# Kernel tuning notes

Hardware: AMD Instinct MI355X
Metric: run time of the kernel (lower is better)

The kernel has to match this reference:

```python
import jax
import jax.numpy as jnp
from jax import lax

D_MODEL = 1024
BATCH = 8
SEQ = 4096
DEPTH = 4

GRID_W = 64
CTX_LEN = 256
N_MIXERS = 2
EXPAND = 2
D_INNER = EXPAND * D_MODEL
RW_HEAD = 64
RW_HEADS = D_INNER // RW_HEAD
R_DECAY = 64
R_AAA = 64
R_MV = 32
HG_DK = 128
HG_HEADS = D_INNER // HG_DK
HG_DV = D_INNER // HG_HEADS
CHUNK = 64
N_RW = (DEPTH + 1) // 2
N_HG = DEPTH // 2
NORM_EPS = 1e-6
LN_X_EPS = 64e-5


def _rmsnorm(x, g):
    xf = x.astype(jnp.float32)
    y = xf * lax.rsqrt(jnp.mean(xf * xf, axis=-1, keepdims=True) + NORM_EPS)
    return (y * g.astype(jnp.float32)).astype(x.dtype)


def _heads(t, n_heads):
    return t.reshape(t.shape[0], t.shape[1], n_heads, t.shape[2] // n_heads)


def _qshift_grid(h, rows):
    b, s, d = h.shape
    q = d // 4
    g = jnp.pad(h.reshape(b, rows, GRID_W, d), ((0, 0), (1, 1), (1, 1), (0, 0)))
    left = g[:, 1:-1, :-2, :q]
    right = g[:, 1:-1, 2:, q:2 * q]
    up = g[:, :-2, 1:-1, 2 * q:3 * q]
    down = g[:, 2:, 1:-1, 3 * q:]
    return jnp.concatenate([left, right, up, down], axis=-1).reshape(b, s, d)


def _shift_seq(h):
    half = h.shape[-1] // 2
    prev = jnp.pad(h[:, :-1, :half], ((0, 0), (1, 0), (0, 0)))
    nxt = jnp.pad(h[:, 1:, half:], ((0, 0), (0, 1), (0, 0)))
    return jnp.concatenate([prev, nxt], axis=-1)


def _rwkv7_features(h, hs, mix, proj, w0, w1, w2, a0, a1, a2, k_k, k_a, v_res, v_first):
    f32 = jnp.float32
    xx = hs - h
    xr, xw, xk, xv, xa, xg = [h + xx * mix[n] for n in range(6)]
    r = xr @ proj[0]
    k = xk @ proj[1]
    v = xv @ proj[2]
    z = jax.nn.silu(xg @ proj[3])
    v_raw = v
    if v_res is not None:
        v0, v1, v2 = v_res
        v = v + (v_first - v) * jax.nn.sigmoid(v0 + (xv @ v1) @ v2)
    kk = _heads(k * k_k, RW_HEADS).astype(f32)
    kk = kk * lax.rsqrt(jnp.maximum(jnp.sum(kk * kk, axis=-1, keepdims=True), 1e-24))
    dirs = []
    for d in range(2):
        u = (w0[d] + jnp.tanh(xw @ w1[d]) @ w2[d]).astype(f32)
        log_w = -jnp.exp(-jax.nn.softplus(-u) - 0.5)
        a = jax.nn.sigmoid((a0[d] + (xa @ a1[d]) @ a2[d]).astype(f32))
        k_d = k.astype(f32) * (1.0 + (a - 1.0) * k_a.astype(f32))
        dirs.append((_heads(log_w, RW_HEADS), _heads(a, RW_HEADS), _heads(k_d, RW_HEADS)))
    return (_heads(r, RW_HEADS).astype(f32), _heads(v, RW_HEADS).astype(f32), z, kk, dirs, v_raw)


def _rwkv7_scan(r, log_w, k, v, kk, a, s0, reverse, emit):
    def step(s, xs):
        w_t, k_t, v_t, kk_t, a_t = xs[:5]
        sa = jnp.einsum('bhvk,bhk->bhv', s, -kk_t)
        s = (s * jnp.exp(w_t)[:, :, None, :] + sa[..., None] * (kk_t * a_t)[:, :, None, :]
             + v_t[..., None] * k_t[:, :, None, :])
        y = jnp.einsum('bhvk,bhk->bhv', s, xs[5]) if emit else None
        return s, y
    xs = (log_w, k, v, kk, a) + ((r,) if emit else ())
    s_last, ys = lax.scan(step, s0, tuple(jnp.moveaxis(t, 1, 0) for t in xs), reverse=reverse)
    return (jnp.moveaxis(ys, 0, 1) if emit else None), s_last


def _rwkv7_out(ys, feats, r_k, ln_w, ln_b, w_o):
    r, v, z, _, dirs, _ = feats
    y = ys[0] + ys[1]
    mu = jnp.mean(y, axis=-1, keepdims=True)
    var = jnp.mean(jnp.square(y - mu), axis=-1, keepdims=True)
    y = (y - mu) * lax.rsqrt(var + LN_X_EPS)
    rk = r_k.astype(jnp.float32).reshape(RW_HEADS, RW_HEAD)
    bonus = sum(jnp.sum(r * kd * rk, axis=-1, keepdims=True) for (_, _, kd) in dirs) * v
    b, t = y.shape[:2]
    y = (y.reshape(b, t, D_INNER) * ln_w.astype(jnp.float32) + ln_b.astype(jnp.float32)
         + bonus.reshape(b, t, D_INNER))
    return (y.astype(z.dtype) * z) @ w_o


def _rwkv7_mixer(h_lat, h_ctx, rows, p, v_res, vf_lat, vf_ctx, ctx_out):
    mix, proj, w_o, w0, w1, w2, a0, a1, a2, k_k, k_a, r_k, ln_w, ln_b = p
    shared = (mix, proj, w0, w1, w2, a0, a1, a2, k_k, k_a, v_res)
    f_ctx = _rwkv7_features(h_ctx, _shift_seq(h_ctx), *shared, vf_ctx)
    f_lat = _rwkv7_features(h_lat, _qshift_grid(h_lat, rows), *shared, vf_lat)
    s0 = jnp.zeros((h_lat.shape[0], RW_HEADS, RW_HEAD, RW_HEAD), jnp.float32)

    def run(f, s_init, emit):
        r, v, _, kk, dirs, _ = f
        outs = [_rwkv7_scan(r, lw, kd, v, kk, a, s_init[d], d == 1, emit)
                for d, (lw, a, kd) in enumerate(dirs)]
        return [o[0] for o in outs], [o[1] for o in outs]

    ys_ctx, s_ctx = run(f_ctx, (s0, s0), ctx_out)
    ys_lat, _ = run(f_lat, s_ctx, True)
    y_lat = _rwkv7_out(ys_lat, f_lat, r_k, ln_w, ln_b, w_o)
    y_ctx = _rwkv7_out(ys_ctx, f_ctx, r_k, ln_w, ln_b, w_o) if ctx_out else None
    return y_lat, y_ctx, f_lat[5], f_ctx[5]


def _hgrn2_features(h, w_in, lb):
    f32 = jnp.float32
    q, f_fwd, f_bwd, i, g = jnp.split(h @ w_in, 5, axis=-1)
    lb = lb.astype(f32)
    dirs = []
    for fl in (f_fwd, f_bwd):
        f = lb + (1.0 - lb) * jax.nn.sigmoid(fl.astype(f32))
        dirs.append((_heads(1.0 - f, HG_HEADS), _heads(jnp.log(f), HG_HEADS)))
    return (_heads(jax.nn.silu(q), HG_HEADS).astype(f32), _heads(i, HG_HEADS).astype(f32), g, dirs)


def _to_chunks(t):
    b, s, h, d = t.shape
    return t.reshape(b, s // CHUNK, CHUNK, h, d).transpose(1, 0, 3, 2, 4)


def _hgrn2_chunk_scan(q, k, v, log_f, s0):
    mask = jnp.tril(jnp.ones((CHUNK, CHUNK), dtype=bool))[:, :, None]

    def step(s, xs):
        q_c, k_c, v_c, lf_c = xs
        cum = jnp.cumsum(lf_c, axis=2)
        diff = jnp.where(mask, cum[:, :, :, None, :] - cum[:, :, None, :, :], -jnp.inf)
        att = jnp.einsum('bhtk,bhsk,bhtsk->bhts', q_c, k_c, jnp.exp(diff))
        y = (jnp.einsum('bhts,bhsv->bhtv', att, v_c)
             + jnp.einsum('bhtk,bhkv->bhtv', q_c * jnp.exp(cum), s))
        last = cum[:, :, -1:, :]
        s = (jnp.exp(last[:, :, 0, :])[..., None] * s
             + jnp.einsum('bhsk,bhsv->bhkv', k_c * jnp.exp(last - cum), v_c))
        return s, y

    s_last, ys = lax.scan(step, s0, tuple(_to_chunks(t) for t in (q, k, v, log_f)))
    nc, b, h, c, d = ys.shape
    return ys.transpose(1, 0, 3, 2, 4).reshape(b, nc * c, h, d), s_last


def _hgrn2_final_state(k, v, log_f):
    cum = jnp.cumsum(log_f, axis=1)
    return jnp.einsum('bthk,bthv->bhkv', k * jnp.exp(cum[:, -1:] - cum), v)


def _hgrn2_out(y, g, gn, w_o):
    y = y * lax.rsqrt(jnp.mean(y * y, axis=-1, keepdims=True) + NORM_EPS) * gn.astype(jnp.float32)
    b, t = y.shape[:2]
    return (y.reshape(b, t, D_INNER).astype(g.dtype) * jax.nn.silu(g)) @ w_o


def _hgrn2_mixer(h_lat, h_ctx, w_in, w_o, gn, lb, ctx_out):
    rev = lambda t: t[:, ::-1]
    q_c, i_c, g_c, dirs_c = _hgrn2_features(h_ctx, w_in, lb)
    q_l, i_l, g_l, dirs_l = _hgrn2_features(h_lat, w_in, lb)
    (k_cf, lf_cf), (k_cb, lf_cb) = dirs_c
    (k_lf, lf_lf), (k_lb, lf_lb) = dirs_l
    if ctx_out:
        s0 = jnp.zeros((h_ctx.shape[0], HG_HEADS, HG_DK, HG_DV), jnp.float32)
        yc_f, s_f = _hgrn2_chunk_scan(q_c, k_cf, i_c, lf_cf, s0)
        yc_b, s_b = _hgrn2_chunk_scan(rev(q_c), rev(k_cb), rev(i_c), rev(lf_cb), s0)
        y_ctx = _hgrn2_out(yc_f + rev(yc_b), g_c, gn, w_o)
    else:
        s_f = _hgrn2_final_state(k_cf, i_c, lf_cf)
        s_b = _hgrn2_final_state(rev(k_cb), rev(i_c), rev(lf_cb))
        y_ctx = None
    yl_f, _ = _hgrn2_chunk_scan(q_l, k_lf, i_l, lf_lf, s_f)
    yl_b, _ = _hgrn2_chunk_scan(rev(q_l), rev(k_lb), rev(i_l), rev(lf_lb), s_b)
    y_lat = _hgrn2_out(yl_f + rev(yl_b), g_l, gn, w_o)
    return y_lat, y_ctx


def setup_inputs(seed: int = 0) -> dict:
    key = jax.random.key(seed)
    ks = iter(jax.random.split(key, 40))
    nrm = lambda shape, scale: scale * jax.random.normal(next(ks), shape, jnp.float32)
    D, DI = D_MODEL, D_INNER
    ramp = (jnp.arange(DI, dtype=jnp.float32) / (DI - 1)) ** 0.9
    return {
        "x": nrm((BATCH, SEQ, D), 1.0),
        "c": nrm((BATCH, D), 1.0),
        "ctx": nrm((BATCH, CTX_LEN, D), 1.0),
        "c_ctx": nrm((D,), 1.0),
        "mod_w": nrm((DEPTH, D, 3 * D), D ** -0.5),
        "mod_b": nrm((DEPTH, 3 * D), 0.01),
        "pre_g": 1.0 + nrm((DEPTH, D), 0.05),
        "post_g": 1.0 + nrm((DEPTH, D), 0.05),
        "rw_mix": jax.random.uniform(next(ks), (N_RW, 6, D), jnp.float32),
        "rw_proj": nrm((N_RW, 4, D, DI), D ** -0.5),
        "rw_wo": nrm((N_RW, DI, D), DI ** -0.5),
        "rw_w0": -6.0 + 5.0 * ramp + nrm((N_RW, 2, DI), 0.1),
        "rw_w1": nrm((N_RW, 2, D, R_DECAY), D ** -0.5),
        "rw_w2": nrm((N_RW, 2, R_DECAY, DI), 0.5 * R_DECAY ** -0.5),
        "rw_a0": nrm((N_RW, 2, DI), 0.1),
        "rw_a1": nrm((N_RW, 2, D, R_AAA), D ** -0.5),
        "rw_a2": nrm((N_RW, 2, R_AAA, DI), R_AAA ** -0.5),
        "rw_v0": nrm((N_RW - 1, DI), 0.1),
        "rw_v1": nrm((N_RW - 1, D, R_MV), D ** -0.5),
        "rw_v2": nrm((N_RW - 1, R_MV, DI), R_MV ** -0.5),
        "rw_kk": 0.85 + nrm((N_RW, DI), 0.05),
        "rw_ka": 1.0 + nrm((N_RW, DI), 0.05),
        "rw_rk": nrm((N_RW, DI), 0.1),
        "rw_lnw": 1.0 + nrm((N_RW, DI), 0.05),
        "rw_lnb": nrm((N_RW, DI), 0.01),
        "hg_win": nrm((N_HG, D, 5 * DI), D ** -0.5),
        "hg_wo": nrm((N_HG, DI, D), DI ** -0.5),
        "hg_gn": 1.0 + nrm((N_HG, HG_DV), 0.05),
        "hg_lb": nrm((DEPTH, DI), 0.1),
    }


def reference(x, c, ctx, c_ctx, mod_w, mod_b, pre_g, post_g, rw_mix, rw_proj, rw_wo, rw_w0, rw_w1,
              rw_w2, rw_a0, rw_a1, rw_a2, rw_v0, rw_v1, rw_v2, rw_kk, rw_ka, rw_rk, rw_lnw, rw_lnb,
              hg_win, hg_wo, hg_gn, hg_lb):
    rows = x.shape[1] // GRID_W
    sc = jax.nn.silu(c)
    scc = jax.nn.silu(c_ctx)
    p_lb = jax.nn.softmax(hg_lb.astype(jnp.float32), axis=0)
    lb_all = jnp.cumsum(p_lb, axis=0) - p_lb[0]
    vf_lat = None
    vf_ctx = None
    for i in range(DEPTH):
        ctx_out = i < DEPTH - 1
        shift, scale, gate = jnp.split(sc @ mod_w[i] + mod_b[i], 3, axis=-1)
        shift_c, scale_c, gate_c = jnp.split(scc @ mod_w[i] + mod_b[i], 3, axis=-1)
        h_lat = _rmsnorm(x, pre_g[i]) * (1.0 + scale[:, None]) + shift[:, None]
        h_ctx = _rmsnorm(ctx, pre_g[i]) * (1.0 + scale_c) + shift_c
        j = i // N_MIXERS
        if i % N_MIXERS == 0:
            p = (rw_mix[j], rw_proj[j], rw_wo[j], rw_w0[j], rw_w1[j], rw_w2[j], rw_a0[j], rw_a1[j],
                 rw_a2[j], rw_kk[j], rw_ka[j], rw_rk[j], rw_lnw[j], rw_lnb[j])
            v_res = None if j == 0 else (rw_v0[j - 1], rw_v1[j - 1], rw_v2[j - 1])
# ... rest of the reference not shown
```

## Files before the change

### kernel.hip

```cpp
#include <hip/hip_runtime.h>
#include <hip/hip_cooperative_groups.h>
#include <cstdio>
#include <cstdint>
namespace cg = cooperative_groups;

typedef unsigned short bf16_t;
using bf16x8 = __attribute__((ext_vector_type(8))) short;
using f32x16 = __attribute__((ext_vector_type(16))) float;
using f32x4 = __attribute__((ext_vector_type(4))) float;
using f2_t = __attribute__((ext_vector_type(2))) float;

constexpr int NB = 8, SEQ = 4096, CTX = 256, TT = 4352, DM = 1024, DI = 2048;
constexpr int GB = 4, NG = NB / GB, NTG = GB * TT;
constexpr int MT = NTG / 128;
constexpr float EPS = 1e-6f;

constexpr size_t OFF_PROJ = 0;
constexpr size_t OFF_RWO = OFF_PROJ + (size_t)2 * 4 * DI * DM;
constexpr size_t OFF_W1 = OFF_RWO + (size_t)2 * DM * DI;
constexpr size_t OFF_A1 = OFF_W1 + (size_t)2 * 128 * DM;
constexpr size_t OFF_V1 = OFF_A1 + (size_t)2 * 128 * DM;
constexpr size_t OFF_V2 = OFF_V1 + (size_t)32 * DM;
constexpr size_t OFF_HWIN = OFF_V2 + (size_t)DI * 32;
constexpr size_t OFF_HWO = OFF_HWIN + (size_t)2 * 5 * DI * DM;
constexpr size_t OFF_W2 = OFF_HWO + (size_t)2 * DM * DI;
constexpr size_t OFF_A2 = OFF_W2 + (size_t)4 * DI * 64;
constexpr size_t WT_TOTAL = OFF_A2 + (size_t)4 * DI * 64;
__device__ bf16_t g_wt[WT_TOTAL];

struct Params {
  const float *x, *c, *ctx, *c_ctx, *mod_w, *mod_b, *pre_g, *post_g, *rw_mix, *rw_proj, *rw_wo, *rw_w0, *rw_w1,
      *rw_w2, *rw_a0, *rw_a1, *rw_a2, *rw_v0, *rw_v1, *rw_v2, *rw_kk, *rw_ka, *rw_rk, *rw_lnw, *rw_lnb, *hg_win,
      *hg_wo, *hg_gn, *hg_lb;
  float* out;
  bf16_t *R, *K, *V, *Z, *WF, *YF, *YB, *VF, *H, *HR, *HR0, *LRW, *LRA, *LRV;
  float *O, *BN, *CTXB, *MODV, *LB;
  unsigned* bar;
};

typedef __bf16 hwbf2_t __attribute__((ext_vector_type(2)));
typedef float hwf2_t __attribute__((ext_vector_type(2)));
__device__ __forceinline__ unsigned pack2(float a, float b) {
  hwf2_t f = {a, b};
  hwbf2_t h = __builtin_convertvector(f, hwbf2_t);
  return __builtin_bit_cast(unsigned, h);
}
__device__ __forceinline__ bf16_t f2bf(float f) { return (bf16_t)(pack2(f, f) & 0xffffu); }
__device__ __forceinline__ float bf2f(bf16_t h) { return __uint_as_float(((unsigned)h) << 16); }
typedef _Float16 h2_t __attribute__((ext_vector_type(2)));
using f16x8 = __attribute__((ext_vector_type(8))) _Float16;
__device__ __forceinline__ unsigned pack2h(float a, float b) {
  h2_t h = {(_Float16)a, (_Float16)b};
  return __builtin_bit_cast(unsigned, h);
}
__device__ __forceinline__ uint4 pack8h(const float* f) {
  uint4 u; u.x = pack2h(f[0], f[1]); u.y = pack2h(f[2], f[3]); u.z = pack2h(f[4], f[5]); u.w = pack2h(f[6], f[7]);
  return u;
}
__device__ __forceinline__ unsigned mixh2(unsigned h, unsigned n, unsigned m) {
  const h2_t hv = __builtin_bit_cast(h2_t, h), nv = __builtin_bit_cast(h2_t, n), mv = __builtin_bit_cast(h2_t, m);
  const h2_t r = hv + (nv - hv) * mv;
  return __builtin_bit_cast(unsigned, r);
}
__device__ __forceinline__ float lo2f(unsigned u) { return __uint_as_float(u << 16); }
__device__ __forceinline__ float hi2f(unsigned u) { return __uint_as_float(u & 0xffff0000u); }
__device__ __forceinline__ float sigmoidf_(float x) { return 1.f / (1.f + __expf(-x)); }
__device__ __forceinline__ float siluf_(float x) { return x / (1.f + __expf(-x)); }

__device__ __forceinline__ void lds_barrier() { asm volatile("s_waitcnt lgkmcnt(0)\n\ts_barrier" ::: "memory"); }

__device__ __forceinline__ int opaque_tid() { int t = threadIdx.x; asm volatile("" : "+v"(t)); return t; }

template <int CTRL>
__device__ __forceinline__ float dppf(float v) {
  return __int_as_float(__builtin_amdgcn_update_dpp(0, __float_as_int(v), CTRL, 0xf, 0xf, true));
}
__device__ __forceinline__ float red4(float v) { v += dppf<0xB1>(v); v += dppf<0x4E>(v); return v; }
__device__ __forceinline__ float red8(float v) { v = red4(v); v += dppf<0x141>(v); return v; }
__device__ __forceinline__ float red16(float v) { v = red8(v); v += dppf<0x140>(v); return v; }
__device__ __forceinline__ float red64(float v) {
  v = red16(v);
  v += __shfl_xor(v, 16);
  v += __shfl_xor(v, 32);
  return v;
}

__device__ __forceinline__ void unpack8(const uint4& u, float* f) {
  f[0] = lo2f(u.x); f[1] = hi2f(u.x); f[2] = lo2f(u.y); f[3] = hi2f(u.y);
  f[4] = lo2f(u.z); f[5] = hi2f(u.z); f[6] = lo2f(u.w); f[7] = hi2f(u.w);
}
__device__ __forceinline__ uint4 pack8(const float* f) {
  uint4 u; u.x = pack2(f[0], f[1]); u.y = pack2(f[2], f[3]); u.z = pack2(f[4], f[5]); u.w = pack2(f[6], f[7]);
  return u;
}


#define XB_TMO      128
#define XB_XCNT(j)  (256  + 64 * (j))
#define XB_XSUB(j)  (1280 + 64 * (j))
#define XB_XGEN(j)  (2304 + 64 * (j))
#define XB_TOP      3328
#define XB_TOPGEN   3392
#define XCD_BAR_WORDS 3456
#define XB_SPIN_CAP (1u << 23)
#define LAS __attribute__((address_space(3)))
__device__ __forceinline__ unsigned xb_ld(unsigned* p)              { return __hip_atomic_load(p, __ATOMIC_RELAXED, __HIP_MEMORY_SCOPE_AGENT); }
__device__ __forceinline__ unsigned xb_add(unsigned* p, unsigned v) { return __hip_atomic_fetch_add(p, v, __ATOMIC_RELAXED, __HIP_MEMORY_SCOPE_AGENT); }
__device__ __forceinline__ unsigned xb_xcc_id() { return (unsigned)__builtin_amdgcn_s_getreg((3 << 11) | 20) & 0xFu; }
#define XB_SPIN(cond, bar) do { unsigned _sp = 0; while (cond) { __builtin_amdgcn_s_sleep(1); \
    if ((++_sp & 255u) == 0u) { if (xb_ld(&(bar)[XB_TMO])) break; if (_sp > XB_SPIN_CAP) { atomicAdd(&(bar)[XB_TMO], 1u); break; } } } } while (0)
struct XcdBarrier { unsigned* bar; unsigned x; volatile LAS unsigned* st; };
__device__ __forceinline__ XcdBarrier xcd_barrier_post(unsigned* bar, volatile LAS unsigned* st) {
  XcdBarrier b; b.bar = bar; b.x = xb_xcc_id(); b.st = st;
  if (threadIdx.x == 0) (void)xb_add(&bar[XB_XCNT(b.x)], 1u);
  return b;
}
__device__ __forceinline__ void xcd_barrier_complete(unsigned* bar, unsigned x, unsigned& nloc, unsigned& nx) {
  const unsigned G = gridDim.x * gridDim.y * gridDim.z;
  unsigned sum, cnt, mine, sp = 0u;
  for (;;) {
    sum = 0u; cnt = 0u; mine = 0u;
#pragma unroll
    for (unsigned j = 0; j < 16; ++j) { const unsigned c = xb_ld(&bar[XB_XCNT(j)]); sum += c; cnt += (c > 0u) ? 1u : 0u; mine = (j == x) ? c : mine; }
    if (sum == G) break;
    __builtin_amdgcn_s_sleep(1);
    if ((++sp & 255u) == 0u) { if (xb_ld(&bar[XB_TMO])) break; if (sp > XB_SPIN_CAP) { atomicAdd(&bar[XB_TMO], 1u); break; } }
  }
  nloc = mine > 0u ? mine : 1u; nx = cnt > 0u ? cnt : 1u;
}
__device__ __forceinline__ void xcd_barrier(const XcdBarrier& b) {
  asm volatile("s_waitcnt vmcnt(0)" ::: "memory");
  __syncthreads();
  if (threadIdx.x == 0) {
    unsigned* bar = b.bar;
    __builtin_amdgcn_s_waitcnt(0);
    unsigned nloc = b.st[0], nx = b.st[1];
    if (nloc == 0u) { xcd_barrier_complete(bar, b.x, nloc, nx); b.st[0] = nloc; b.st[1] = nx; }
    const unsigned old = xb_add(&bar[XB_XSUB(b.x)], 1u);
    const unsigned gen = old / nloc;
    if (old + 1u == (gen + 1u) * nloc) {
      __builtin_amdgcn_fence(__ATOMIC_RELEASE, "agent");
      asm volatile("s_waitcnt vmcnt(0)" ::: "memory");
      const unsigned og = xb_add(&bar[XB_TOP], 1u);
      const unsigned tg = og / nx;
      if (og + 1u == (tg + 1u) * nx) xb_add(&bar[XB_TOPGEN], 1u);
      else XB_SPIN(xb_ld(&bar[XB_TOPGEN]) == tg, bar);
      __builtin_amdgcn_fence(__ATOMIC_ACQUIRE, "agent");
      xb_add(&bar[XB_XGEN(b.x)], 1u);
      asm volatile("s_waitcnt vmcnt(0)" ::: "memory");
    } else {
// ... 251 lines not shown
      n2 = z4; if ((vm >> 8) & 1u) n2 = *(const uint4*)(np + 2 * astep);
      n3 = z4; if ((vm >> 12) & 1u) n3 = *(const uint4*)(np + 3 * astep);
    }
  };
  auto mix8 = [&](const uint4& hv, const uint4& nv, const uint4& mv) -> uint4 {
    uint4 o;
    o.x = mixh2(hv.x, nv.x, mv.x); o.y = mixh2(hv.y, nv.y, mv.y); o.z = mixh2(hv.z, nv.z, mv.z); o.w = mixh2(hv.w, nv.w, mv.w);
    return o;
  };
  auto store_lds = [&](int kt, int buf) {
    bf16_t* ad = As + (buf * TM + row0) * LDK + ch;
    bf16_t* bd = Bs + (buf * 128 + row0) * LDK + ch;
    if (AMODE == 1) {
      const uint4 mv = *(const uint4*)((const bf16_t*)mixs + kt * 64 + ch);
      *(uint4*)(ad + 0 * LDK) = mix8(a0, n0, mv);
      *(uint4*)(ad + 8 * LDK) = mix8(a1, n1, mv);
      *(uint4*)(ad + 16 * LDK) = mix8(a2, n2, mv);
      *(uint4*)(ad + 24 * LDK) = mix8(a3, n3, mv);
    } else {
      *(uint4*)(ad + 0 * LDK) = a0;
      *(uint4*)(ad + 8 * LDK) = a1;
      *(uint4*)(ad + 16 * LDK) = a2;
      *(uint4*)(ad + 24 * LDK) = a3;
    }
    *(uint4*)(bd + 0 * LDK) = b0;
    *(uint4*)(bd + 8 * LDK) = b1;
    *(uint4*)(bd + 16 * LDK) = b2;
    *(uint4*)(bd + 24 * LDK) = b3;
  };
  auto compute = [&](int buf) {
    const bf16_t* ab = As + (buf * TM + wm * 64 + (lane & 31)) * LDK + (lane >> 5) * 8;
    const bf16_t* bb = Bs + (buf * 128 + wn * 64 + (lane & 31)) * LDK + (lane >> 5) * 8;
#pragma unroll
    for (int kk = 0; kk < 4; ++kk) {
      const bf16x8 af0 = *(const bf16x8*)(ab + kk * 16), af1 = *(const bf16x8*)(ab + 32 * LDK + kk * 16);
      const bf16x8 bf0 = *(const bf16x8*)(bb + kk * 16), bf1 = *(const bf16x8*)(bb + 32 * LDK + kk * 16);
      if (AMODE == 1) {
        const f16x8 ha0 = __builtin_bit_cast(f16x8, af0), ha1 = __builtin_bit_cast(f16x8, af1);
        const f16x8 hb0 = __builtin_bit_cast(f16x8, bf0), hb1 = __builtin_bit_cast(f16x8, bf1);
        acc[0][0] = __builtin_amdgcn_mfma_f32_32x32x16_f16(ha0, hb0, acc[0][0], 0, 0, 0);
        acc[0][1] = __builtin_amdgcn_mfma_f32_32x32x16_f16(ha0, hb1, acc[0][1], 0, 0, 0);
        acc[1][0] = __builtin_amdgcn_mfma_f32_32x32x16_f16(ha1, hb0, acc[1][0], 0, 0, 0);
        acc[1][1] = __builtin_amdgcn_mfma_f32_32x32x16_f16(ha1, hb1, acc[1][1], 0, 0, 0);
      } else {
        acc[0][0] = __builtin_amdgcn_mfma_f32_32x32x16_bf16(af0, bf0, acc[0][0], 0, 0, 0);
        acc[0][1] = __builtin_amdgcn_mfma_f32_32x32x16_bf16(af0, bf1, acc[0][1], 0, 0, 0);
        acc[1][0] = __builtin_amdgcn_mfma_f32_32x32x16_bf16(af1, bf0, acc[1][0], 0, 0, 0);
        acc[1][1] = __builtin_amdgcn_mfma_f32_32x32x16_bf16(af1, bf1, acc[1][1], 0, 0, 0);
      }
    }
  };
  load_regs(0);
  lds_barrier();
  store_lds(0, 0);
  if (KT > 1) load_regs(1);
  lds_barrier();
  for (int kt = 0; kt < KT; ++kt) {
    if (kt + 1 < KT) store_lds(kt + 1, (kt + 1) & 1);
    if (kt + 2 < KT) load_regs(kt + 2);
    compute(kt & 1);
    lds_barrier();
  }
  float* Cs = (float*)smem;
#pragma unroll
  for (int i = 0; i < 2; ++i)
#pragma unroll
    for (int j = 0; j < 2; ++j)
#pragma unroll
      for (int r = 0; r < 16; ++r)
        Cs[(wm * 64 + i * 32 + (r & 3) + 8 * (r >> 2) + 4 * (lane >> 5)) * 132 + wn * 64 + j * 32 + (lane & 31)] = acc[i][j][r];
  lds_barrier();
#pragma unroll 2
  for (int it = 0; it < 8; ++it) {
    const int idx = it * 256 + tid, row = idx >> 4, c8 = (idx & 15) * 8;
    const float4 v0 = *(const float4*)(Cs + row * 132 + c8), v1 = *(const float4*)(Cs + row * 132 + c8 + 4);
    float v[8] = {v0.x, v0.y, v0.z, v0.w, v1.x, v1.y, v1.z, v1.w};
    epi(m0 + row, c8, v);
  }
}

__device__ __forceinline__ void phase_rw_proj(const Params& p, int j, char* smem, int zonly, int bid, int nb) {
  const int ntn = zonly ? 16 : (j == 0 ? 50 : 67);
  const float* mixb = p.rw_mix + (size_t)j * 6 * DM;
  for (int tile = bid; tile < MT * ntn; tile += nb) {
    const int mt = tile / ntn, ntl = tile % ntn, m0 = mt * 128;
    const int nt = zonly ? 48 + ntl : (ntl < 48 ? ntl : ntl + 16);
    if (nt < 64) {
      const int pi = nt >> 4, n0 = (nt & 15) * 128;
      const int mi = pi == 0 ? 0 : (pi == 1 ? 2 : (pi == 2 ? 3 : 5));
      const bf16_t* Bw = g_wt + OFF_PROJ + ((size_t)(j * 4 + pi) * DI + n0) * DM;
      bf16_t* dst = pi == 0 ? p.R : (pi == 1 ? p.K : (pi == 2 ? p.V : p.Z));
      if (pi == 3) {
        gemm_tile<1>(p.HR, DM, mixb + mi * DM, m0, DM, Bw, 128, smem,
                     [&](int row, int col, float* v) {
#pragma unroll
        for (int e = 0; e < 8; ++e) v[e] = siluf_(v[e]);
        *(uint4*)(dst + (size_t)row * DI + n0 + col) = pack8(v); });
      } else {
        gemm_tile<1>(p.HR, DM, mixb + mi * DM, m0, DM, Bw, 128, smem,
                     [&](int row, int col, float* v) { *(uint4*)(dst + (size_t)row * DI + n0 + col) = pack8(v); });
      }
    } else if (nt == 64) {
      gemm_tile<1>(p.HR, DM, mixb + 1 * DM, m0, DM, g_wt + OFF_W1 + (size_t)j * 128 * DM, 128, smem,
                   [&](int row, int col, float* v) {
#pragma unroll
        for (int e = 0; e < 8; ++e) v[e] = tanhf(v[e]);
        *(uint4*)(p.LRW + (size_t)row * 128 + col) = pack8(v); });
    } else if (nt == 65) {
      gemm_tile<1>(p.HR, DM, mixb + 4 * DM, m0, DM, g_wt + OFF_A1 + (size_t)j * 128 * DM, 128, smem,
                   [&](int row, int col, float* v) { *(uint4*)(p.LRA + (size_t)row * 128 + col) = pack8(v); });
    } else if (nt == 66) {
      gemm_tile<1>(p.HR, DM, mixb + 3 * DM, m0, DM, g_wt + OFF_V1, 32, smem, [&](int row, int col, float* v) {
        if (col < 32) *(uint4*)(p.LRV + (size_t)row * 32 + col) = pack8(v);
      });
    } else {
      const int n0 = (nt - 67) * 128;
      const bf16_t* Bw = g_wt + OFF_PROJ + ((size_t)2 * DI + n0) * DM;
      gemm_tile<1>(p.HR0, DM, p.rw_mix + 3 * DM, m0, DM, Bw, 128, smem,
                   [&](int row, int col, float* v) { *(uint4*)(p.VF + (size_t)row * DI + n0 + col) = pack8(v); });
    }
  }
}

__device__ __forceinline__ void phase_rw_lr2(const Params& p, int j, char* smem) {
  for (int tile = blockIdx.x; tile < MT * 16; tile += gridDim.x) {
    const int mt = tile / 16, nt = tile % 16, m0 = mt * 128;
    const int n0 = nt * 128;
    const bf16_t* Bw = g_wt + OFF_V2 + (size_t)n0 * 32;
    const float* v0 = p.rw_v0 + n0;
    gemm_tile<0>(p.LRV, 32, nullptr, m0, 32, Bw, 128, smem, [&](int row, int col, float* v) {
      const size_t idx = (size_t)row * DI + n0 + col;
      float vv[8], vf[8];
      unpack8(*(const uint4*)(p.V + idx), vv); unpack8(*(const uint4*)(p.VF + idx), vf);
#pragma unroll
      for (int e = 0; e < 8; ++e) vv[e] += (vf[e] - vv[e]) * sigmoidf_(v[e] + v0[col + e]);
      *(uint4*)(p.V + idx) = pack8(vv);
    });
  }
}

constexpr int RCH = 32;
__device__ __forceinline__ int scan_pos(int dir, int s) { return dir == 0 ? s : (s < CTX ? CTX - 1 - s : TT + CTX - 1 - s); }

__device__ __forceinline__ void phase_rw_scan(const Params& p, int j, char* smem) {
  float* op = (float*)smem;
  float* vv = op + RCH * 4 * 64;
  float* sc = vv + RCH * 64;
  float* LWs = sc + RCH * 2;
  float* AAs = LWs + RCH * 64;
  float* yb = AAs;
  bf16_t* LRs = (bf16_t*)(AAs + RCH * 64);
  const int tid = opaque_tid(), lane = tid & 63, w = tid >> 6;
  const int ptau = tid >> 3, pc8 = (tid & 7) * 8;
  const int r2 = lane >> 3, ko = (lane & 7) * 8;
  const int row0 = w * 16 + r2, row1 = row0 + 8;
  for (int unit = blockIdx.x; unit < GB * 64; unit += gridDim.x) {
    const int bl = unit >> 6, h = (unit >> 1) & 31, dir = unit & 1;
    bf16_t* Y = dir == 0 ? p.YF : p.YB;
    float pkk[8], pka[8], prk[8];
#pragma unroll
    for (int e = 0; e < 8; ++e) {
      const int cc = j * DI + h * 64 + pc8 + e;
      pkk[e] = p.rw_kk[cc]; pka[e] = p.rw_ka[cc]; prk[e] = p.rw_rk[cc];
    }
    __syncthreads();
    const int mm = w >> 1, nh = w & 1;
    const float bias = (mm == 0 ? p.rw_w0 : p.rw_a0)[((size_t)j * 2 + dir) * DI + h * 64 + nh * 32 + (lane & 31)];
    bf16x8 wfr[4];
    {
      const bf16_t* w2g = g_wt + (mm == 0 ? OFF_W2 : OFF_A2) + (((size_t)j * 2 + dir) * DI + h * 64 + nh * 32 + (lane & 31)) * 64 + (lane >> 5) * 8;
#pragma unroll
      for (int kk = 0; kk < 4; ++kk) wfr[kk] = *(const bf16x8*)(w2g + kk * 16);
    }
    f2_t S0[4], S1[4];
#pragma unroll
    for (int e = 0; e < 4; ++e) { S0[e] = f2_t{0.f, 0.f}; S1[e] = f2_t{0.f, 0.f}; }
    uint4 gr, gk, gv, gl0, gl1;
    const int lmat = (tid & 7) >> 2, lcol = (tid & 3) * 16;
    auto gload = [&](int chunk) {
      const int pos = scan_pos(dir, chunk * RCH + ptau);
      const size_t tg = (size_t)bl * TT + pos;
      const size_t base = tg * DI + h * 64 + pc8;
      gr = *(const uint4*)(p.R + base); gk = *(const uint4*)(p.K + base); gv = *(const uint4*)(p.V + base);
      const bf16_t* lr = (lmat == 0 ? p.LRW : p.LRA) + tg * 128 + dir * 64 + lcol;
      gl0 = *(const uint4*)(lr); gl1 = *(const uint4*)(lr + 8);
    };
    gload(0);
    for (int chunk = 0; chunk < TT / RCH; ++chunk) {
      *(uint4*)(LRs + (lmat * RCH + ptau) * 72 + lcol) = gl0;
      *(uint4*)(LRs + (lmat * RCH + ptau) * 72 + lcol + 8) = gl1;
      lds_barrier();
      {
        f32x16 acc;
#pragma unroll
        for (int r = 0; r < 16; ++r) acc[r] = 0.f;
#pragma unroll
        for (int kk = 0; kk < 4; ++kk) {
          const bf16x8 af = *(const bf16x8*)(LRs + (mm * RCH + (lane & 31)) * 72 + kk * 16 + (lane >> 5) * 8);
          acc = __builtin_amdgcn_mfma_f32_32x32x16_bf16(af, wfr[kk], acc, 0, 0, 0);
        }
        const int chn = nh * 32 + (lane & 31), hh = lane >> 5;
        if (mm == 0) {
          float lwv[16], pf[16], own[4], oth[4];
#pragma unroll
          for (int r = 0; r < 16; ++r) lwv[r] = -0.60653066f * sigmoidf_(acc[r] + bias);
#pragma unroll
          for (int g = 0; g < 4; ++g) {
            pf[g * 4] = lwv[g * 4];
            pf[g * 4 + 1] = pf[g * 4] + lwv[g * 4 + 1];
            pf[g * 4 + 2] = pf[g * 4 + 1] + lwv[g * 4 + 2];
            pf[g * 4 + 3] = pf[g * 4 + 2] + lwv[g * 4 + 3];
            own[g] = pf[g * 4 + 3];
            oth[g] = __shfl_xor(own[g], 32);
          }
          float base = 0.f;
#pragma unroll
          for (int g = 0; g < 4; ++g) {
            const float off = base + (hh ? oth[g] : 0.f);
#pragma unroll
            for (int q = 0; q < 4; ++q) {
              const int t = q + 8 * g + 4 * hh;
              const float c = off + pf[g * 4 + q];
              LWs[t * 64 + chn] = c;
            }
            base += own[g] + oth[g];
          }
        } else {
#pragma unroll
          for (int r = 0; r < 16; ++r) {
            const int t = (r & 3) + 8 * (r >> 2) + 4 * hh;
            AAs[t * 64 + chn] = sigmoidf_(acc[r] + bias);
          }
        }
      }
      lds_barrier();
      {
        float r[8], k[8], v[8], cm[8], cp[8], a[8];
        unpack8(gr, r); unpack8(gk, k); unpack8(gv, v);
#pragma unroll
        for (int e = 0; e < 8; ++e) {
          cm[e] = LWs[ptau * 64 + pc8 + e]; cp[e] = ptau > 0 ? LWs[(ptau - 1) * 64 + pc8 + e] : 0.f; a[e] = AAs[ptau * 64 + pc8 + e];
        }
        float kkv[8], ss = 0.f;
#pragma unroll
        for (int e = 0; e < 8; ++e) { kkv[e] = k[e] * pkk[e]; ss += kkv[e] * kkv[e]; }
        ss = red8(ss);
        const float inv = rsqrtf(fmaxf(ss, 1e-24f));
        float br = 0.f, kr = 0.f, bon = 0.f;
        float o0[8], o1[8], o2[8], o3[8];
#pragma unroll
        for (int e = 0; e < 8; ++e) {
          const float kkn = kkv[e] * inv;
          const float P = __expf(cm[e]), Pp = __expf(cp[e]);
          const float iP = 1.f / P;
          const float kd = k[e] * (1.f + (a[e] - 1.f) * pka[e]);
          const float bb = kkn * a[e];
          o0[e] = -kkn * Pp; o1[e] = r[e] * P; o2[e] = bb * iP; o3[e] = kd * iP;
          br += bb * r[e]; kr += kd * r[e]; bon += r[e] * kd * prk[e];
        }
        br = red8(br); kr = red8(kr); bon = red8(bon);
        float* od = op + ptau * 256 + pc8;
        *(float4*)(od) = make_float4(o0[0], o0[1], o0[2], o0[3]); *(float4*)(od + 4) = make_float4(o0[4], o0[5], o0[6], o0[7]);
        *(float4*)(od + 64) = make_float4(o1[0], o1[1], o1[2], o1[3]); *(float4*)(od + 68) = make_float4(o1[4], o1[5], o1[6], o1[7]);
        *(float4*)(od + 128) = make_float4(o2[0], o2[1], o2[2], o2[3]); *(float4*)(od + 132) = make_float4(o2[4], o2[5], o2[6], o2[7]);
        *(float4*)(od + 192) = make_float4(o3[0], o3[1], o3[2], o3[3]); *(float4*)(od + 196) = make_float4(o3[4], o3[5], o3[6], o3[7]);
        float* vd = vv + ptau * 64 + pc8;
        *(float4*)(vd) = make_float4(v[0], v[1], v[2], v[3]); *(float4*)(vd + 4) = make_float4(v[4], v[5], v[6], v[7]);
        if ((tid & 7) == 0) {
          sc[ptau * 2] = br; sc[ptau * 2 + 1] = kr;
          const int pos = scan_pos(dir, chunk * RCH + ptau);
          p.BN[((size_t)dir * NTG + (size_t)bl * TT + pos) * 32 + h] = bon;
        }
      }
      lds_barrier();
      if (chunk + 1 < TT / RCH) gload(chunk + 1);
      {
        struct StepOps { float4 n0, n1, q0, q1, b0, b1, k0, k1; float v0, v1; float2 s; };
        auto ldops = [&](StepOps& o, int tau) {
          const float* ob = op + tau * 256 + ko;
          o.n0 = *(const float4*)(ob); o.n1 = *(const float4*)(ob + 4);
          o.q0 = *(const float4*)(ob + 64); o.q1 = *(const float4*)(ob + 68);
          o.b0 = *(const float4*)(ob + 128); o.b1 = *(const float4*)(ob + 132);
          o.k0 = *(const float4*)(ob + 192); o.k1 = *(const float4*)(ob + 196);
          o.v0 = vv[tau * 64 + row0]; o.v1 = vv[tau * 64 + row1];
          o.s = *(const float2*)(sc + tau * 2);
        };
        auto dostep = [&](const StepOps& o, int tau) {
          const float nk[8] = {o.n0.x, o.n0.y, o.n0.z, o.n0.w, o.n1.x, o.n1.y, o.n1.z, o.n1.w};
          const float rr[8] = {o.q0.x, o.q0.y, o.q0.z, o.q0.w, o.q1.x, o.q1.y, o.q1.z, o.q1.w};
          const float bb[8] = {o.b0.x, o.b0.y, o.b0.z, o.b0.w, o.b1.x, o.b1.y, o.b1.z, o.b1.w};
          const float kd[8] = {o.k0.x, o.k0.y, o.k0.z, o.k0.w, o.k1.x, o.k1.y, o.k1.z, o.k1.w};
          f2_t a10 = {0.f, 0.f}, a11 = {0.f, 0.f}, a20 = {0.f, 0.f}, a21 = {0.f, 0.f};
#pragma unroll
          for (int e = 0; e < 4; ++e) {
            const f2_t nk2 = {nk[2 * e], nk[2 * e + 1]}, rr2 = {rr[2 * e], rr[2 * e + 1]};
            a10 = __builtin_elementwise_fma(S0[e], nk2, a10); a11 = __builtin_elementwise_fma(S1[e], nk2, a11);
            a20 = __builtin_elementwise_fma(S0[e], rr2, a20); a21 = __builtin_elementwise_fma(S1[e], rr2, a21);
          }
          float d10 = a10.x + a10.y, d11 = a11.x + a11.y, d20 = a20.x + a20.y, d21 = a21.x + a21.y;
          d10 = red8(d10); d11 = red8(d11); d20 = red8(d20); d21 = red8(d21);
          const float y0 = d20 + d10 * o.s.x + o.v0 * o.s.y;
          const float y1 = d21 + d11 * o.s.x + o.v1 * o.s.y;
          const f2_t sa0 = {d10, d10}, sa1 = {d11, d11}, vv0 = {o.v0, o.v0}, vv1 = {o.v1, o.v1};
#pragma unroll
          for (int e = 0; e < 4; ++e) {
            const f2_t bb2 = {bb[2 * e], bb[2 * e + 1]}, kd2 = {kd[2 * e], kd[2 * e + 1]};
            S0[e] = __builtin_elementwise_fma(sa0, bb2, __builtin_elementwise_fma(vv0, kd2, S0[e]));
            S1[e] = __builtin_elementwise_fma(sa1, bb2, __builtin_elementwise_fma(vv1, kd2, S1[e]));
          }
          if ((lane & 7) == 0) { yb[tau * 64 + row0] = y0; yb[tau * 64 + row1] = y1; }
        };
        StepOps oa, ob2;
        ldops(oa, 0);
#pragma unroll 1
        for (int tau = 0; tau < RCH; tau += 2) {
          ldops(ob2, tau + 1);
          dostep(oa, tau);
          ldops(oa, tau + 2);
          dostep(ob2, tau + 1);
        }
#pragma unroll
        for (int e = 0; e < 4; ++e) {
          const f2_t pc = {__expf(LWs[(RCH - 1) * 64 + ko + 2 * e]), __expf(LWs[(RCH - 1) * 64 + ko + 2 * e + 1])};
          S0[e] *= pc; S1[e] *= pc;
        }
      }
      lds_barrier();
      {
        const int pos = scan_pos(dir, chunk * RCH + ptau);
        const float* ys = yb + ptau * 64 + pc8;
        float yv[8];
#pragma unroll
        for (int e = 0; e < 8; ++e) yv[e] = ys[e];
        *(uint4*)(Y + ((size_t)bl * TT + pos) * DI + h * 64 + pc8) = pack8(yv);
      }
    }
    lds_barrier();
// ... 7 lines not shown
#pragma unroll
  for (int e = 0; e < 8; ++e) { lnw[e] = p.rw_lnw[j * DI + c0 + e]; lnb[e] = p.rw_lnb[j * DI + c0 + e]; }
  for (int tg = blockIdx.x; tg < NTG; tg += gridDim.x) {
    const size_t base = (size_t)tg * DI + c0;
    float yf[8], yb[8], v[8], z[8];
    unpack8(*(const uint4*)(p.YF + base), yf); unpack8(*(const uint4*)(p.YB + base), yb);
    unpack8(*(const uint4*)(p.V + base), v); unpack8(*(const uint4*)(p.Z + base), z);
    const float bon = p.BN[(size_t)tg * 32 + h] + p.BN[((size_t)NTG + tg) * 32 + h];
    float y[8], s = 0.f;
#pragma unroll
    for (int e = 0; e < 8; ++e) { y[e] = yf[e] + yb[e]; s += y[e]; }
    const float mu = red8(s) * (1.f / 64.f);
    float s2 = 0.f;
#pragma unroll
    for (int e = 0; e < 8; ++e) { y[e] -= mu; s2 += y[e] * y[e]; }
    const float rstd = rsqrtf(red8(s2) * (1.f / 64.f) + 64e-5f);
#pragma unroll
    for (int e = 0; e < 8; ++e) y[e] = (y[e] * rstd * lnw[e] + lnb[e] + bon * v[e]) * z[e];
    *(uint4*)(p.YF + base) = pack8(y);
  }
}

__device__ __forceinline__ void phase_out(const Params& p, const bf16_t* wo, char* smem) {
  for (int tile = blockIdx.x; tile < MT * 8; tile += gridDim.x) {
    const int mt = tile / 8, nt = tile % 8, m0 = mt * 128, n0 = nt * 128;
    const bf16_t* Bw = wo + (size_t)n0 * DI;
    gemm_tile<0>(p.YF, DI, nullptr, m0, DI, Bw, 128, smem,
                 [&](int row, int col, float* v) {
      float* o = p.O + (size_t)row * DM + n0 + col;
      *(float4*)o = make_float4(v[0], v[1], v[2], v[3]); *(float4*)(o + 4) = make_float4(v[4], v[5], v[6], v[7]); });
  }
}

__device__ __forceinline__ void phase_hg_proj(const Params& p, int j, char* smem) {
  const int layer = 2 * j + 1;
  for (int tile = blockIdx.x; tile < MT * 80; tile += gridDim.x) {
    const int mt = tile / 80, nt = tile % 80, m0 = mt * 128;
    const int seg = nt >> 4, n0 = (nt & 15) * 128;
    const bf16_t* Bw = g_wt + OFF_HWIN + ((size_t)j * 5 * DI + (size_t)seg * DI + n0) * DM;
    bf16_t* dst = seg == 0 ? p.R : (seg == 1 ? p.K : (seg == 2 ? p.WF : (seg == 3 ? p.V : p.Z)));
    if (seg == 0 || seg == 4) {
      gemm_tile<0>(p.H, DM, nullptr, m0, DM, Bw, 128, smem, [&](int row, int col, float* v) {
#pragma unroll
        for (int e = 0; e < 8; ++e) v[e] = siluf_(v[e]);
        *(uint4*)(dst + (size_t)row * DI + n0 + col) = pack8(v); });
    } else if (seg == 3) {
      gemm_tile<0>(p.H, DM, nullptr, m0, DM, Bw, 128, smem,
                   [&](int row, int col, float* v) { *(uint4*)(dst + (size_t)row * DI + n0 + col) = pack8(v); });
    } else {
      const float* lbp = p.LB + layer * DI + n0;
      gemm_tile<0>(p.H, DM, nullptr, m0, DM, Bw, 128, smem, [&](int row, int col, float* v) {
        const float4 l0 = *(const float4*)(lbp + col), l1 = *(const float4*)(lbp + col + 4);
        const float lb[8] = {l0.x, l0.y, l0.z, l0.w, l1.x, l1.y, l1.z, l1.w};
#pragma unroll
        for (int e = 0; e < 8; ++e) v[e] = __logf(lb[e] + (1.f - lb[e]) * sigmoidf_(v[e]));
        *(uint4*)(dst + (size_t)row * DI + n0 + col) = pack8(v); });
    }
  }
}

constexpr int HC = 32;
constexpr int QS = 136;
constexpr int SS = 40;
__device__ __forceinline__ void phase_hg_scan(const Params& p, int layer, char* smem) {
  bf16_t* qe = (bf16_t*)smem;
  bf16_t* ke = qe + HC * QS;
  bf16_t* kdT = ke + HC * QS;
  bf16_t* vT = kdT + 128 * SS;
  bf16_t* att = vT + 64 * SS;
  bf16_t* ST = att + HC * SS;
  float* dC = (float*)(ST + 64 * QS);
  const int tid = opaque_tid(), lane = tid & 63, w = tid >> 6;
  for (int unit = blockIdx.x; unit < GB * 64; unit += gridDim.x) {
    const int vs = unit & 1, dir = (unit >> 1) & 1, h = (unit >> 2) & 15, bl = unit >> 6;
    const bf16_t* FL = dir == 0 ? p.K : p.WF;
    bf16_t* Y = dir == 0 ? p.YF : p.YB;
    const int st = lane & 31, cg = w * 2 + (lane >> 5), kb = cg * 16, vb = cg * 8;
    f32x16 sacc[2];
#pragma unroll
    for (int r = 0; r < 16; ++r) { sacc[0][r] = 0.f; sacc[1][r] = 0.f; }
    __syncthreads();
    for (int idx = tid; idx < 64 * QS / 2; idx += 256) ((unsigned*)ST)[idx] = 0u;
    uint4 gq0, gq1, gf0, gf1, gvv;
    auto gload = [&](int chunk) {
      const int pos = scan_pos(dir, chunk * HC + st);
      const size_t base = ((size_t)bl * TT + pos) * DI + h * 128;
      gq0 = *(const uint4*)(p.R + base + kb); gq1 = *(const uint4*)(p.R + base + kb + 8);
      gf0 = *(const uint4*)(FL + base + kb); gf1 = *(const uint4*)(FL + base + kb + 8);
      gvv = *(const uint4*)(p.V + base + vs * 64 + vb);
    };
    gload(0);
    for (int chunk = 0; chunk < TT / HC; ++chunk) {
      float q[16], cum[16], one[16];
      {
        unpack8(gq0, q); unpack8(gq1, q + 8); unpack8(gf0, cum); unpack8(gf1, cum + 8);
#pragma unroll
        for (int e = 0; e < 16; ++e) {
          float c = cum[e];
          one[e] = 1.f - __expf(c);
          c += __int_as_float(__builtin_amdgcn_update_dpp(0, __float_as_int(c), 0x111, 0xf, 0xf, false));
          c += __int_as_float(__builtin_amdgcn_update_dpp(0, __float_as_int(c), 0x112, 0xf, 0xf, false));
          c += __int_as_float(__builtin_amdgcn_update_dpp(0, __float_as_int(c), 0x114, 0xf, 0xf, false));
          c += __int_as_float(__builtin_amdgcn_update_dpp(0, __float_as_int(c), 0x118, 0xf, 0xf, false));
          c += __int_as_float(__builtin_amdgcn_update_dpp(0, __float_as_int(c), 0x142, 0xa, 0xf, false));
          cum[e] = c;
        }
      }
      const uint4 vreg = gvv;
      lds_barrier();
      {
        float qo[16], ko[16];
#pragma unroll
        for (int e = 0; e < 16; ++e) {
          const float c31 = __int_as_float(__builtin_amdgcn_readlane(__float_as_int(cum[e]), 31));
          const float c63 = __int_as_float(__builtin_amdgcn_readlane(__float_as_int(cum[e]), 63));
          const float cC = (lane >> 5) ? c63 : c31;
          const float ec = __expf(fmaxf(cum[e], -80.f));
          const float inv = 1.f / ec;
          const float eC = __expf(cC);
          qo[e] = q[e] * ec;
          ko[e] = one[e] * inv;
          kdT[(kb + e) * SS + st] = f2bf(one[e] * inv * eC);
          if (st == 31) dC[kb + e] = eC;
        }
        *(uint4*)(qe + st * QS + kb) = pack8(qo); *(uint4*)(qe + st * QS + kb + 8) = pack8(qo + 8);
        *(uint4*)(ke + st * QS + kb) = pack8(ko); *(uint4*)(ke + st * QS + kb + 8) = pack8(ko + 8);
        const bf16_t* vp = (const bf16_t*)&vreg;
#pragma unroll
        for (int e = 0; e < 8; ++e) vT[(vb + e) * SS + st] = vp[e];
      }
      lds_barrier();
      if (chunk + 1 < TT / HC) gload(chunk + 1);
      {
        const int mi = w >> 1, ni = w & 1;
        f32x4 a4 = {0.f, 0.f, 0.f, 0.f};
#pragma unroll
        for (int kk = 0; kk < 4; ++kk) {
          const bf16x8 af = *(const bf16x8*)(qe + (mi * 16 + (lane & 15)) * QS + kk * 32 + (lane >> 4) * 8);
          const bf16x8 bf = *(const bf16x8*)(ke + (ni * 16 + (lane & 15)) * QS + kk * 32 + (lane >> 4) * 8);
          a4 = __builtin_amdgcn_mfma_f32_16x16x32_bf16(af, bf, a4, 0, 0, 0);
        }
        const int s = ni * 16 + (lane & 15);
#pragma unroll
        for (int r = 0; r < 4; ++r) {
          const int t = mi * 16 + (lane >> 4) * 4 + r;
          att[t * SS + s] = f2bf(s <= t ? a4[r] : 0.f);
        }
      }
      lds_barrier();
      {
#pragma unroll
        for (int mh = 0; mh < 2; ++mh) {
          f32x4 y4 = {0.f, 0.f, 0.f, 0.f};
          {
            const bf16x8 af = *(const bf16x8*)(att + (mh * 16 + (lane & 15)) * SS + (lane >> 4) * 8);
            const bf16x8 bf = *(const bf16x8*)(vT + (w * 16 + (lane & 15)) * SS + (lane >> 4) * 8);
            y4 = __builtin_amdgcn_mfma_f32_16x16x32_bf16(af, bf, y4, 0, 0, 0);
          }
#pragma unroll
          for (int kk = 0; kk < 4; ++kk) {
            const bf16x8 af = *(const bf16x8*)(qe + (mh * 16 + (lane & 15)) * QS + kk * 32 + (lane >> 4) * 8);
            const bf16x8 bf = *(const bf16x8*)(ST + (w * 16 + (lane & 15)) * QS + kk * 32 + (lane >> 4) * 8);
            y4 = __builtin_amdgcn_mfma_f32_16x16x32_bf16(af, bf, y4, 0, 0, 0);
          }
#pragma unroll
          for (int r = 0; r < 4; ++r) {
            const int t = mh * 16 + (lane >> 4) * 4 + r;
            const int pos = scan_pos(dir, chunk * HC + t);
            Y[((size_t)bl * TT + pos) * DI + h * 128 + vs * 64 + w * 16 + (lane & 15)] = f2bf(y4[r]);
          }
        }
      }
      lds_barrier();
      {
        float dk[16];
#pragma unroll
        for (int r = 0; r < 16; ++r) dk[r] = dC[w * 32 + (r & 3) + 8 * (r >> 2) + 4 * (lane >> 5)];
#pragma unroll
        for (int nt = 0; nt < 2; ++nt) {
#pragma unroll
          for (int r = 0; r < 16; ++r) sacc[nt][r] *= dk[r];
#pragma unroll
          for (int ks = 0; ks < 2; ++ks) {
            const bf16x8 af = *(const bf16x8*)(kdT + (w * 32 + (lane & 31)) * SS + ks * 16 + (lane >> 5) * 8);
            const bf16x8 bf = *(const bf16x8*)(vT + (nt * 32 + (lane & 31)) * SS + ks * 16 + (lane >> 5) * 8);
            sacc[nt] = __builtin_amdgcn_mfma_f32_32x32x16_bf16(af, bf, sacc[nt], 0, 0, 0);
          }
#pragma unroll
          for (int gq = 0; gq < 4; ++gq) {
            uint2 u;
            u.x = pack2(sacc[nt][gq * 4 + 0], sacc[nt][gq * 4 + 1]);
            u.y = pack2(sacc[nt][gq * 4 + 2], sacc[nt][gq * 4 + 3]);
            *(uint2*)(ST + (nt * 32 + (lane & 31)) * QS + w * 32 + gq * 8 + (lane >> 5) * 4) = u;
          }
        }
      }
    }
    lds_barrier();
  }
}

// ... 107 lines not shown
```

Before: 14.45 ms.

## Use fast reciprocal math, XCD-aware tile mapping, and hoisted scan address bases

Replaces IEEE divisions in sigmoid, SiLU and the scan kernels with the hardware reciprocal, and swaps library tanhf for an exp-based approximation. Tile assignment in the RWKV projection phase is remapped so blocks on the same XCD (bid mod 8) share N-tile columns, which should improve L2 reuse of weight tiles. Per-unit base pointers in the RWKV and HGRN scan loaders are hoisted out of the per-chunk load lambdas. The fast reciprocal and the tanh formula trade a little accuracy for fewer ALU ops. The remapped tile order changes load balance across blocks.

```diff
diff --git a/kernel.hip b/kernel.hip
--- a/kernel.hip
+++ b/kernel.hip
@@ -64,8 +64,10 @@
 }
 __device__ __forceinline__ float lo2f(unsigned u) { return __uint_as_float(u << 16); }
 __device__ __forceinline__ float hi2f(unsigned u) { return __uint_as_float(u & 0xffff0000u); }
-__device__ __forceinline__ float sigmoidf_(float x) { return 1.f / (1.f + __expf(-x)); }
-__device__ __forceinline__ float siluf_(float x) { return x / (1.f + __expf(-x)); }
+__device__ __forceinline__ float rcpf_(float x) { return __builtin_amdgcn_rcpf(x); }
+__device__ __forceinline__ float sigmoidf_(float x) { return rcpf_(1.f + __expf(-x)); }
+__device__ __forceinline__ float siluf_(float x) { return x * rcpf_(1.f + __expf(-x)); }
+__device__ __forceinline__ float tanhf_(float x) { return 1.f - 2.f * rcpf_(1.f + __expf(2.f * x)); }
 
 __device__ __forceinline__ void lds_barrier() { asm volatile("s_waitcnt lgkmcnt(0)\n\ts_barrier" ::: "memory"); }
 
@@ -483,8 +485,11 @@
 __device__ __forceinline__ void phase_rw_proj(const Params& p, int j, char* smem, int zonly, int bid, int nb) {
   const int ntn = zonly ? 16 : (j == 0 ? 50 : 67);
   const float* mixb = p.rw_mix + (size_t)j * 6 * DM;
-  for (int tile = bid; tile < MT * ntn; tile += nb) {
-    const int mt = tile / ntn, ntl = tile % ntn, m0 = mt * 128;
+  const bool xaware = (nb & 7) == 0;
+  const int xcd = xaware ? (bid & 7) : 0, slot = xaware ? (bid >> 3) : bid, nslots = xaware ? (nb >> 3) : nb;
+  const int ntx = xaware ? (ntn - xcd + 7) / 8 : ntn;
+  for (int li = slot; li < MT * ntx; li += nslots) {
+    const int mt = li / ntx, ntl = xaware ? xcd + 8 * (li % ntx) : (li % ntx), m0 = mt * 128;
     const int nt = zonly ? 48 + ntl : (ntl < 48 ? ntl : ntl + 16);
     if (nt < 64) {
       const int pi = nt >> 4, n0 = (nt & 15) * 128;
@@ -505,7 +510,7 @@
       gemm_tile<1>(p.HR, DM, mixb + 1 * DM, m0, DM, g_wt + OFF_W1 + (size_t)j * 128 * DM, 128, smem,
                    [&](int row, int col, float* v) {
 #pragma unroll
-        for (int e = 0; e < 8; ++e) v[e] = tanhf(v[e]);
+        for (int e = 0; e < 8; ++e) v[e] = tanhf_(v[e]);
         *(uint4*)(p.LRW + (size_t)row * 128 + col) = pack8(v); });
     } else if (nt == 65) {
       gemm_tile<1>(p.HR, DM, mixb + 4 * DM, m0, DM, g_wt + OFF_A1 + (size_t)j * 128 * DM, 128, smem,
@@ -578,12 +583,16 @@
     for (int e = 0; e < 4; ++e) { S0[e] = f2_t{0.f, 0.f}; S1[e] = f2_t{0.f, 0.f}; }
     uint4 gr, gk, gv, gl0, gl1;
     const int lmat = (tid & 7) >> 2, lcol = (tid & 3) * 16;
+    const size_t ubase = (size_t)bl * TT * DI + h * 64 + pc8;
+    const bf16_t* const rp = p.R + ubase;
+    const bf16_t* const kp = p.K + ubase;
+    const bf16_t* const vp_ = p.V + ubase;
+    const bf16_t* const lrp = (lmat == 0 ? p.LRW : p.LRA) + (size_t)bl * TT * 128 + dir * 64 + lcol;
     auto gload = [&](int chunk) {
       const int pos = scan_pos(dir, chunk * RCH + ptau);
-      const size_t tg = (size_t)bl * TT + pos;
-      const size_t base = tg * DI + h * 64 + pc8;
-      gr = *(const uint4*)(p.R + base); gk = *(const uint4*)(p.K + base); gv = *(const uint4*)(p.V + base);
-      const bf16_t* lr = (lmat == 0 ? p.LRW : p.LRA) + tg * 128 + dir * 64 + lcol;
+      const size_t o = (size_t)pos * DI;
+      gr = *(const uint4*)(rp + o); gk = *(const uint4*)(kp + o); gv = *(const uint4*)(vp_ + o);
+      const bf16_t* lr = lrp + (size_t)pos * 128;
       gl0 = *(const uint4*)(lr); gl1 = *(const uint4*)(lr + 8);
     };
     gload(0);
@@ -653,7 +662,7 @@
         for (int e = 0; e < 8; ++e) {
           const float kkn = kkv[e] * inv;
           const float P = __expf(cm[e]), Pp = __expf(cp[e]);
-          const float iP = 1.f / P;
+          const float iP = rcpf_(P);
           const float kd = k[e] * (1.f + (a[e] - 1.f) * pka[e]);
           const float bb = kkn * a[e];
           o0[e] = -kkn * Pp; o1[e] = r[e] * P; o2[e] = bb * iP; o3[e] = kd * iP;
@@ -827,12 +836,16 @@
     __syncthreads();
     for (int idx = tid; idx < 64 * QS / 2; idx += 256) ((unsigned*)ST)[idx] = 0u;
     uint4 gq0, gq1, gf0, gf1, gvv;
+    const size_t ubase = (size_t)bl * TT * DI + h * 128;
+    const bf16_t* const qp = p.R + ubase + kb;
+    const bf16_t* const fp_ = FL + ubase + kb;
+    const bf16_t* const ip = p.V + ubase + vs * 64 + vb;
     auto gload = [&](int chunk) {
       const int pos = scan_pos(dir, chunk * HC + st);
-      const size_t base = ((size_t)bl * TT + pos) * DI + h * 128;
-      gq0 = *(const uint4*)(p.R + base + kb); gq1 = *(const uint4*)(p.R + base + kb + 8);
-      gf0 = *(const uint4*)(FL + base + kb); gf1 = *(const uint4*)(FL + base + kb + 8);
-      gvv = *(const uint4*)(p.V + base + vs * 64 + vb);
+      const size_t o = (size_t)pos * DI;
+      gq0 = *(const uint4*)(qp + o); gq1 = *(const uint4*)(qp + o + 8);
+      gf0 = *(const uint4*)(fp_ + o); gf1 = *(const uint4*)(fp_ + o + 8);
+      gvv = *(const uint4*)(ip + o);
     };
     gload(0);
     for (int chunk = 0; chunk < TT / HC; ++chunk) {
@@ -861,7 +874,7 @@
           const float c63 = __int_as_float(__builtin_amdgcn_readlane(__float_as_int(cum[e]), 63));
           const float cC = (lane >> 5) ? c63 : c31;
           const float ec = __expf(fmaxf(cum[e], -80.f));
-          const float inv = 1.f / ec;
+          const float inv = rcpf_(ec);
           const float eC = __expf(cC);
           qo[e] = q[e] * ec;
           ko[e] = one[e] * inv;
```

New measurement: 13.90 ms. -3.8%, faster.
